# Performance work log

Hardware: AMD Instinct MI355X
Metric: run time of the kernel (lower is better)

## Reference

```python
"""Two-layer hybrid decoder trunk (causal), all SEQ positions at once.

Layer 0 (even): RMSNorm -> ONE combined input projection whose columns are
partitioned between two parallel head groups:
  A: chunked gMLP spatial gating (16 channel groups, causal 128x128 position
     mixing inside each 128-position chunk), widened by a SiLU gate path,
  B: Mamba-2 SSD (32 heads x 64, 4 B/C groups, state 128, causal depthwise
     conv on x/B/C, chunked scan, SiLU-gated grouped RMSNorm),
  branch outputs concatenated -> ONE output projection -> residual add.
Layer 1 (odd): RMSNorm -> one projection to q1/q2, k1/k2, v and a SiLU gate ->
  differential attention (16 heads, ALiBi on both softmax maps, learned lambda,
  per-head RMSNorm * (1 - lambda_init)) -> gate -> output projection -> residual.
Final RMSNorm.

Input x: (BATCH, SEQ, D_MODEL) float32. Output: (BATCH, SEQ, D_MODEL).
"""
import math
import jax, jax.numpy as jnp
from jax import lax

D_MODEL = 2048
BATCH = 8
SEQ = 2048
DEPTH = 2

CHUNK = 128
NORM_EPS = 1e-5

GMLP_WIDTH = D_MODEL
GMLP_GROUPS = 16
GMLP_GROUP_DIM = GMLP_WIDTH // GMLP_GROUPS
SSD_WIDTH = D_MODEL
SSD_HEAD_DIM = 64
SSD_HEADS = SSD_WIDTH // SSD_HEAD_DIM
SSD_GROUPS = 4
SSD_STATE = 128
SSD_CONV = 4
SSD_BC_DIM = SSD_GROUPS * SSD_STATE
SSD_CONV_DIM = SSD_WIDTH + 2 * SSD_BC_DIM
EVEN_MIX = GMLP_WIDTH + SSD_WIDTH
EVEN_SPLITS = (2 * GMLP_WIDTH,
               3 * GMLP_WIDTH,
               3 * GMLP_WIDTH + SSD_WIDTH,
               3 * GMLP_WIDTH + SSD_WIDTH + SSD_CONV_DIM)
EVEN_IN = EVEN_SPLITS[-1] + SSD_HEADS

DIFF_HEADS = 16
DIFF_HEAD_DIM = 64
DIFF_V_DIM = 2 * DIFF_HEAD_DIM
DIFF_WIDTH = DIFF_HEADS * DIFF_V_DIM
ODD_IN = 4 * DIFF_WIDTH


def rms_norm(x, g):
    xf = x.astype(jnp.float32)
    y = xf * lax.rsqrt(jnp.mean(xf * xf, axis=-1, keepdims=True) + NORM_EPS)
    return (y * g.astype(jnp.float32)).astype(x.dtype)


def layer_norm(x, g, b):
    xf = x.astype(jnp.float32)
    mu = jnp.mean(xf, axis=-1, keepdims=True)
    var = jnp.mean(jnp.square(xf - mu), axis=-1, keepdims=True)
    y = (xf - mu) * lax.rsqrt(var + NORM_EPS)
    return (y * g.astype(jnp.float32) + b.astype(jnp.float32)).astype(x.dtype)


def gated_group_rms_norm(y, z, g, n_groups):
    yz = y.astype(jnp.float32) * jax.nn.silu(z.astype(jnp.float32))
    shp = yz.shape
    yz = yz.reshape(shp[:-1] + (n_groups, shp[-1] // n_groups))
    yz = yz * lax.rsqrt(jnp.mean(yz * yz, axis=-1, keepdims=True) + NORM_EPS)
    return (yz.reshape(shp) * g.astype(jnp.float32)).astype(z.dtype)


def causal_depthwise_conv(x, w, bias):
    k = w.shape[0]
    out = lax.conv_general_dilated(
        x, w[:, None, :].astype(x.dtype), window_strides=(1,),
        padding=((k - 1, 0),), dimension_numbers=('NWC', 'WIO', 'NWC'),
        feature_group_count=x.shape[-1])
    return out + bias.astype(x.dtype)


def ssd_chunked_scan(x, dt, a, bmat, cmat):
    """Mamba-2 SSD. x: (b,L,H,P); dt: (b,L,H) f32; a: (H,) f32 (negative);
    bmat, cmat: (b,L,G,N). Head h uses group h // (H // G). Returns (b,L,H,P) f32."""
    b, L, H, P = x.shape
    G, N = bmat.shape[2], bmat.shape[3]
    R = H // G
    nc = L // CHUNK
    xdt = (x.astype(jnp.float32) * dt[..., None]).reshape(b, nc, CHUNK, G, R, P)
    adt = (dt * a).reshape(b, nc, CHUNK, G, R)
    a_cum = jnp.cumsum(adt, axis=2)
    bm = bmat.astype(jnp.float32).reshape(b, nc, CHUNK, G, N)
    cm = cmat.astype(jnp.float32).reshape(b, nc, CHUNK, G, N)
    causal = jnp.tril(jnp.ones((CHUNK, CHUNK), dtype=bool))
    seg = a_cum[:, :, :, None] - a_cum[:, :, None, :]
    decay = jnp.exp(jnp.where(causal[None, None, :, :, None, None], seg, -jnp.inf))
    cb = jnp.einsum('bclgn,bcsgn->bclsg', cm, bm)
    y_diag = jnp.einsum('bclsg,bclsgr,bcsgrp->bclgrp', cb, decay, xdt)
    decay_to_end = jnp.exp(a_cum[:, :, -1:] - a_cum)
    states = jnp.einsum('bclgn,bclgr,bclgrp->bcgrpn', bm, decay_to_end, xdt)
    chunk_decay = jnp.exp(a_cum[:, :, -1])

    def step(carry, inp):
        st, dec = inp
        return carry * dec[..., None, None] + st, carry

    init = jnp.zeros((b, G, R, P, N), jnp.float32)
    _, prev = lax.scan(step, init, (jnp.moveaxis(states, 1, 0), jnp.moveaxis(chunk_decay, 1, 0)))
    prev = jnp.moveaxis(prev, 0, 1)
    y_off = jnp.einsum('bclgn,bcgrpn,bclgr->bclgrp', cm, prev, jnp.exp(a_cum))
    return (y_diag + y_off).reshape(b, L, H, P)


def even_layer(x, norm_g, w_in, gmlp_ln_g, gmlp_ln_b, spatial_w, spatial_b,
               conv_w, conv_b, dt_bias, a_log, d_skip, ssm_norm_g, w_out):
    b, L, _ = x.shape
    h = rms_norm(x, norm_g)
    proj = h @ w_in.astype(h.dtype)
    uv, z_a, z_b, xbc, dt_raw = jnp.split(proj, list(EVEN_SPLITS), axis=-1)

    u, v = jnp.split(jax.nn.gelu(uv), 2, axis=-1)
    v = layer_norm(v, gmlp_ln_g, gmlp_ln_b)
    nc = L // CHUNK
    v = v.reshape(b, nc, CHUNK, GMLP_GROUPS, GMLP_GROUP_DIM)
    causal = jnp.tril(jnp.ones((CHUNK, CHUNK), dtype=bool))
    w_s = jnp.where(causal[None], spatial_w, 0).astype(v.dtype)
    v_mix = jnp.einsum('gts,bnsgc->bntgc', w_s, v) + spatial_b.T.astype(v.dtype)[None, None, :, :, None]
    y_a = u * v_mix.reshape(b, L, GMLP_WIDTH) * jax.nn.silu(z_a)

    xbc = jax.nn.silu(causal_depthwise_conv(xbc, conv_w, conv_b))
    xs, bmat, cmat = jnp.split(xbc, [SSD_WIDTH, SSD_WIDTH + SSD_BC_DIM], axis=-1)
    xs = xs.reshape(b, L, SSD_HEADS, SSD_HEAD_DIM)
    bmat = bmat.reshape(b, L, SSD_GROUPS, SSD_STATE)
    cmat = cmat.reshape(b, L, SSD_GROUPS, SSD_STATE)
    dt = jax.nn.softplus(dt_raw.astype(jnp.float32) + dt_bias.astype(jnp.float32))
    a = -jnp.exp(a_log.astype(jnp.float32))
    y = ssd_chunked_scan(xs, dt, a, bmat, cmat) + d_skip.astype(jnp.float32)[:, None] * xs.astype(jnp.float32)
    y_b = gated_group_rms_norm(y.reshape(b, L, SSD_WIDTH), z_b, ssm_norm_g, SSD_GROUPS)

    y_cat = jnp.concatenate([y_a, y_b.astype(y_a.dtype)], axis=-1)
    return x + (y_cat @ w_out.astype(y_cat.dtype)).astype(x.dtype)


def odd_layer(x, norm_g, w_in, lambda_q1, lambda_k1, lambda_q2, lambda_k2,
              subln_g, w_out, layer_idx):
    b, L, _ = x.shape
    h = rms_norm(x, norm_g)
    proj = h @ w_in.astype(h.dtype)
    q, k, v, gate = jnp.split(proj, 4, axis=-1)
    q = q.reshape(b, L, DIFF_HEADS, 2, DIFF_HEAD_DIM).transpose(0, 2, 3, 1, 4)
    k = k.reshape(b, L, DIFF_HEADS, 2, DIFF_HEAD_DIM).transpose(0, 2, 3, 1, 4)
    v = v.reshape(b, L, DIFF_HEADS, DIFF_V_DIM).transpose(0, 2, 1, 3)

    lambda_init = 0.8 - 0.6 * math.exp(-0.3 * layer_idx)
    lam = (jnp.exp(jnp.sum(lambda_q1.astype(jnp.float32) * lambda_k1.astype(jnp.float32)))
           - jnp.exp(jnp.sum(lambda_q2.astype(jnp.float32) * lambda_k2.astype(jnp.float32)))
           + lambda_init)
    slopes = 2.0 ** (-8.0 * (jnp.arange(DIFF_HEADS, dtype=jnp.float32) + 1.0) / DIFF_HEADS)
    scale = DIFF_HEAD_DIM ** -0.5

    outs = []
    for i in range(L // CHUNK):
        n_k = (i + 1) * CHUNK
        q_blk = q[:, :, :, i * CHUNK:n_k]
        s = jnp.einsum('bhiqd,bhikd->bhiqk', q_blk, k[:, :, :, :n_k]).astype(jnp.float32) * scale
        q_pos = i * CHUNK + jnp.arange(CHUNK)
        dist = (q_pos[:, None] - jnp.arange(n_k)[None, :]).astype(jnp.float32)
        s = s - slopes[:, None, None, None] * dist
        s = jnp.where(dist >= 0, s, -jnp.inf)
        p = jax.nn.softmax(s, axis=-1)
        attn = p[:, :, 0] - lam * p[:, :, 1]
        outs.append(jnp.einsum('bhqk,bhkv->bhqv', attn.astype(v.dtype), v[:, :, :n_k]))
    o = jnp.concatenate(outs, axis=2)
    o = rms_norm(o, subln_g) * (1.0 - lambda_init)
    o = o.transpose(0, 2, 1, 3).reshape(b, L, DIFF_WIDTH) * jax.nn.silu(gate)
    return x + (o @ w_out.astype(o.dtype)).astype(x.dtype)


def setup_inputs(seed: int = 0) -> dict:
    key = jax.random.key(seed)
    ks = jax.random.split(key, 24)
    f32 = jnp.float32
    nrm = lambda k, shp, s: jax.random.normal(k, shp, f32) * s
    x = jax.random.normal(ks[0], (BATCH, SEQ, D_MODEL), f32)
    causal = jnp.tril(jnp.ones((CHUNK, CHUNK), f32))
    dt = jnp.exp(jax.random.uniform(ks[9], (SSD_HEADS,), f32) * (math.log(0.1) - math.log(0.001)) + math.log(0.001))
    return {
        "x": x,
        "l0_norm_g": 1.0 + nrm(ks[1], (D_MODEL,), 0.02),
        "l0_w_in": nrm(ks[2], (D_MODEL, EVEN_IN), D_MODEL ** -0.5),
        "l0_gmlp_ln_g": 1.0 + nrm(ks[3], (GMLP_WIDTH,), 0.02),
        "l0_gmlp_ln_b": nrm(ks[4], (GMLP_WIDTH,), 0.02),
        "l0_spatial_w": nrm(ks[5], (GMLP_GROUPS, CHUNK, CHUNK), 1.0) * causal * lax.rsqrt(jnp.arange(1, CHUNK + 1, dtype=f32))[:, None],
        "l0_spatial_b": 1.0 + nrm(ks[6], (GMLP_GROUPS, CHUNK), 0.1),
        "l0_conv_w": nrm(ks[7], (SSD_CONV, SSD_CONV_DIM), SSD_CONV ** -0.5),
        "l0_conv_b": nrm(ks[8], (SSD_CONV_DIM,), 0.02),
        "l0_dt_bias": dt + jnp.log(-jnp.expm1(-dt)),
        "l0_a_log": jnp.log(jax.random.uniform(ks[10], (SSD_HEADS,), f32, 1.0, 16.0)),
        "l0_d_skip": 1.0 + nrm(ks[11], (SSD_HEADS,), 0.1),
        "l0_ssm_norm_g": 1.0 + nrm(ks[12], (SSD_WIDTH,), 0.02),
        "l0_w_out": nrm(ks[13], (EVEN_MIX, D_MODEL), EVEN_MIX ** -0.5),
        "l1_norm_g": 1.0 + nrm(ks[14], (D_MODEL,), 0.02),
        "l1_w_in": nrm(ks[15], (D_MODEL, ODD_IN), D_MODEL ** -0.5),
        "l1_lambda_q1": nrm(ks[16], (DIFF_HEAD_DIM,), 0.1),
        "l1_lambda_k1": nrm(ks[17], (DIFF_HEAD_DIM,), 0.1),
        "l1_lambda_q2": nrm(ks[18], (DIFF_HEAD_DIM,), 0.1),
        "l1_lambda_k2": nrm(ks[19], (DIFF_HEAD_DIM,), 0.1),
        "l1_subln_g": 1.0 + nrm(ks[20], (DIFF_V_DIM,), 0.02),
        "l1_w_out": nrm(ks[21], (DIFF_WIDTH, D_MODEL), DIFF_WIDTH ** -0.5),
        "final_norm_g": 1.0 + nrm(ks[22], (D_MODEL,), 0.02),
    }


def reference(x, l0_norm_g, l0_w_in, l0_gmlp_ln_g, l0_gmlp_ln_b, l0_spatial_w,
              l0_spatial_b, l0_conv_w, l0_conv_b, l0_dt_bias, l0_a_log, l0_d_skip,
              l0_ssm_norm_g, l0_w_out, l1_norm_g, l1_w_in, l1_lambda_q1,
              l1_lambda_k1, l1_lambda_q2, l1_lambda_k2, l1_subln_g, l1_w_out,
              final_norm_g):
    for layer in range(DEPTH):
        if layer % 2 == 0:
            x = even_layer(x, l0_norm_g, l0_w_in, l0_gmlp_ln_g, l0_gmlp_ln_b,
                           l0_spatial_w, l0_spatial_b, l0_conv_w, l0_conv_b,
                           l0_dt_bias, l0_a_log, l0_d_skip, l0_ssm_norm_g, l0_w_out)
        else:
            x = odd_layer(x, l1_norm_g, l1_w_in, l1_lambda_q1, l1_lambda_k1,
                          l1_lambda_q2, l1_lambda_k2, l1_subln_g, l1_w_out, layer)
    return rms_norm(x, final_norm_g)
```

## Files before the change

### kernel.hip

```cpp
#include <hip/hip_runtime.h>
#include <hip/hip_cooperative_groups.h>
#include <cstdio>
#include <cstdint>
#include <cmath>
namespace cg = cooperative_groups;
namespace pg8 {
#define PG8_LAS __attribute__((address_space(3)))
typedef unsigned short bf16_t;
typedef short bf16x8 __attribute__((ext_vector_type(8)));
typedef float f32x4 __attribute__((ext_vector_type(4)));
typedef unsigned u32x4 __attribute__((ext_vector_type(4)));
constexpr int BM = 256, BK = 64, HALF = 128, HTB = HALF * BK * 2  , STAGE_BYTES = 8 * HTB, NXCD = 8, WGM = 8;

__host__ __device__ __forceinline__ int lds_byte(int r, int c) { const int st = (r >> 4) * 2 + (c >> 5), rr = r & 15, cc = c & 31, ob = rr * 64 + cc * 2; return st * 1024 + (ob ^ (((ob >> 9) & 1) << 5)); }
__host__ __device__ __forceinline__ void stage_rc(int b, int& R, int& C) { const int st = b / 1024, sb = b % 1024, swz = sb ^ (((sb >> 9) & 1) << 5); R = (st >> 1) * 16 + swz / 64; C = (st & 1) * 32 + (swz % 64) / 2; }
__host__ __device__ __forceinline__ int perm32(int rho) { const int n = rho >> 4, i = rho & 15; return 8 * (i >> 2) + 4 * n + (i & 3); }

struct Unit { int pm, pn; };
struct Gemm { const bf16_t* A; const bf16_t* Bt; int M, N, K; };

struct StaticOrder {
    int nM, nN, nwg, G, c;
    __host__ __device__ void init(int M, int N, int G_, int c_) { nM = M / BM; nN = N / BM; nwg = nM * nN; G = G_; c = c_; }
    __host__ __device__ bool next(int i, Unit& u) const {
// ... 67 lines not shown
            const char* a1 = cA + (size_t)(t + 1) * kstep;
            const char* a2 = last ? nA : cA + (size_t)(t + 2) * kstep; const char* b2 = last ? nB : cB + (size_t)(t + 2) * kstep;
            const char* a3 = a2 + kstep; const char* b3 = b2 + kstep;
            if (last && has_next) S.a_ready(nxt);
            if constexpr (SP2) {
            PG8_LDB(B0, 0, 0); PG8_LDB(B1, 0, 1); PG8_SCHED; PG8_LDA(At, 0, 0); PG8_STAGE(PG8_SA(1, 1), a1 + hstep, voffA);
            PG8_WAIT_V(8); PG8_WAIT_L(0); PG8_BAR; PG8_MMA(0, 0, At, B0); PG8_MMA(0, 1, At, B1); PG8_BAR; PG8_SCHED;
            PG8_LDA(At, 0, 1); PG8_STAGE(PG8_SB(0, 0), b2, voffB); PG8_STAGE(PG8_SB(0, 1), b2 + hstep, voffB); PG8_STAGE(PG8_SA(0, 0), a2, voffA);
            PG8_WAIT_V(8); PG8_WAIT_L(0); PG8_BAR; PG8_MMA(1, 0, At, B0); PG8_MMA(1, 1, At, B1); PG8_BAR; PG8_SCHED;
            PG8_LDB(B0, 1, 0); PG8_LDB(B1, 1, 1); PG8_SCHED; PG8_LDA(At, 1, 0); PG8_STAGE(PG8_SA(0, 1), a2 + hstep, voffA);
            PG8_WAIT_V(8); PG8_WAIT_L(0); PG8_BAR; PG8_MMA(0, 0, At, B0); PG8_MMA(0, 1, At, B1); PG8_BAR; PG8_SCHED;
            PG8_LDA(At, 1, 1); PG8_STAGE(PG8_SB(1, 0), b3, voffB); PG8_STAGE(PG8_SB(1, 1), b3 + hstep, voffB); PG8_STAGE(PG8_SA(1, 0), a3, voffA);
            PG8_WAIT_V(8); PG8_WAIT_L(0); PG8_BAR; PG8_MMA(1, 0, At, B0); PG8_MMA(1, 1, At, B1); PG8_BAR; PG8_SCHED;
            } else {
            PG8_LDB(B0, 0, 0); PG8_SCHED; PG8_LDA(At, 0, 0); PG8_STAGE(PG8_SA(1, 1), a1 + hstep, voffA);
            PG8_WAIT_L(8); PG8_BAR; PG8_WAIT_L(0); PG8_MMA(0, 0, At, B0); PG8_BAR; PG8_SCHED;
            PG8_LDB(B1, 0, 1); PG8_STAGE(PG8_SB(0, 0), b2, voffB);
            PG8_BAR; PG8_WAIT_L(0); PG8_MMA(0, 1, At, B1); PG8_BAR;
            PG8_LDA(At, 0, 1); PG8_STAGE(PG8_SA(0, 0), a2, voffA);
            PG8_BAR; PG8_WAIT_L(0); PG8_MMA(1, 0, At, B0); PG8_BAR; PG8_SCHED;
            PG8_STAGE(PG8_SB(0, 1), b2 + hstep, voffB);
            PG8_WAIT_V(6); PG8_BAR; PG8_MMA(1, 1, At, B1); PG8_BAR;
            PG8_LDB(B0, 1, 0); PG8_SCHED; PG8_LDA(At, 1, 0); PG8_STAGE(PG8_SA(0, 1), a2 + hstep, voffA);
            PG8_WAIT_L(8); PG8_BAR; PG8_WAIT_L(0); PG8_MMA(0, 0, At, B0); PG8_BAR; PG8_SCHED;
            PG8_LDB(B1, 1, 1); PG8_STAGE(PG8_SB(1, 0), b3, voffB);
            PG8_BAR; PG8_WAIT_L(0); PG8_MMA(0, 1, At, B1); PG8_BAR;
            PG8_LDA(At, 1, 1); PG8_STAGE(PG8_SA(1, 0), a3, voffA);
            PG8_BAR; PG8_WAIT_L(0); PG8_MMA(1, 0, At, B0); PG8_BAR; PG8_SCHED;
            PG8_STAGE(PG8_SB(1, 1), b3 + hstep, voffB);
            PG8_WAIT_V(6); PG8_BAR; PG8_MMA(1, 1, At, B1); PG8_BAR;
            }
        }
        if constexpr (ALIGN_EPI) { if (wr == 0) PG8_BAR; }
        if constexpr (!Epi::AFTER_DRAIN) { E(acc, cur, wr, wc, fr, fq); S.done(cur); }
        if (!has_next) break;
#pragma unroll
        for (int a = 0; a < 2; ++a)
#pragma unroll
            for (int b = 0; b < 2; ++b)
#pragma unroll
                for (int m = 0; m < 4; ++m)
#pragma unroll
                    for (int n = 0; n < 2; ++n) acc[a][b][m][n] = (f32x4){0.f, 0.f, 0.f, 0.f};
        cur = nxt; cA = nA; cB = nB; ++ui;
        if constexpr (ALIGN_EPI) { if (wr == 1) PG8_BAR; }
    }
    PG8_WAIT_V(0);
    if constexpr (!ALIGN_EPI) { if (wr == 0) PG8_BAR; }
    PG8_BAR;
    if constexpr (Epi::AFTER_DRAIN) { E.fused(acc, cur, wr, wc, fr, fq, lds, wid, lane); S.done(cur); }
#undef PG8_SA
#undef PG8_SB
#undef PG8_STAGE
#undef PG8_LDA
#undef PG8_LDB
#undef PG8_MMA
#undef PG8_WAIT_V
#undef PG8_WAIT_L
#undef PG8_BAR
#undef PG8_SCHED
}
}

#define LAS __attribute__((address_space(3)))
typedef unsigned short bf16;
typedef unsigned u32x4 __attribute__((ext_vector_type(4)));
typedef unsigned u32x2 __attribute__((ext_vector_type(2)));
typedef float f32x4 __attribute__((ext_vector_type(4)));
typedef float f32x16 __attribute__((ext_vector_type(16)));
typedef short bf16x8 __attribute__((ext_vector_type(8)));
typedef short v4i16_t __attribute__((ext_vector_type(4)));

constexpr int M = 16384, DM = 2048, SEQ = 2048, NBATCH = 8, NCH = 16;
constexpr int N0P = 11264, N0R = 11296;
constexpr float EPS = 1e-5f;
constexpr float LOG2E = 1.4426950408889634f;
constexpr float QSCALE = 0.125f * LOG2E;
constexpr float LAMBDA_INIT = 0.35550906f;
constexpr size_t MiB = 1u << 20;
constexpr size_t WS_ST0 = 0, WS_ST1 = 128 * 1024, WS_ST2 = 192 * 1024, WS_CD = 256 * 1024, WS_LAM = 300 * 1024;
constexpr size_t WS_RS0 = 320 * 1024;
constexpr size_t WS_DT = 1 * MiB, WS_WSP = 3 * MiB, WS_W0IN = 4 * MiB, WS_W0OUT = 49 * MiB, WS_W1IN = 65 * MiB, WS_W1OUT = 97 * MiB;
constexpr size_t WS_YCAT = 105 * MiB, WS_ZA = 233 * MiB, WS_V = 297 * MiB, WS_H0 = 361 * MiB, WS_XT = 425 * MiB, WS_CN = 489 * MiB, WS_END = 505 * MiB;
constexpr size_t WS_Q = WS_YCAT, WS_K = WS_YCAT + 64 * MiB, WS_X1 = WS_ZA, WS_STATES = WS_V, WS_VT = WS_H0, WS_X1B = WS_H0, WS_O = WS_ZA, WS_VV = WS_XT, WS_X2B = WS_YCAT;
constexpr size_t DO_XBC = 0, DO_BN = 96 * MiB, DO_BT = 112 * MiB, DO_PREV = 0, DO_G = 0;
constexpr int LDS_BYTES = 147456;
constexpr int ST_BOFF = 4096;
constexpr int GM_UOFF = 128 * 272, GM_ZOFF = 2 * 128 * 272, GM_WOFF = 3 * 128 * 272;
static_assert(4 * 128 * 272 <= LDS_BYTES - 512, "gMLP LDS map");

__device__ __forceinline__ unsigned pk2(float lo, float hi) {
    typedef float f2 __attribute__((ext_vector_type(2))); typedef __bf16 b2 __attribute__((ext_vector_type(2)));
    f2 v = {lo, hi}; b2 b = __builtin_convertvector(v, b2); return __builtin_bit_cast(unsigned, b);
}
__device__ __forceinline__ float bflo(unsigned u) { return __uint_as_float(u << 16); }
__device__ __forceinline__ float bfhi(unsigned u) { return __uint_as_float(u & 0xffff0000u); }
__device__ __forceinline__ void unpack8(u32x4 r, float* f) { f[0] = bflo(r.x); f[1] = bfhi(r.x); f[2] = bflo(r.y); f[3] = bfhi(r.y); f[4] = bflo(r.z); f[5] = bfhi(r.z); f[6] = bflo(r.w); f[7] = bfhi(r.w); }
__device__ __forceinline__ u32x4 pack8(const float* f) { u32x4 o; o.x = pk2(f[0], f[1]); o.y = pk2(f[2], f[3]); o.z = pk2(f[4], f[5]); o.w = pk2(f[6], f[7]); return o; }
__device__ __forceinline__ float fexp2(float x) { return __builtin_amdgcn_exp2f(x); }
__device__ __forceinline__ float gelu_f(float x) { const float z = 1.5957691216057308f * (x + 0.044715f * x * x * x); return x * __builtin_amdgcn_rcpf(1.0f + __expf(-z)); }
__device__ __forceinline__ float silu_f(float x) { return x * __builtin_amdgcn_rcpf(1.0f + __expf(-x)); }
__device__ __forceinline__ int crow(int r, int h) { return (r & 3) + 8 * (r >> 2) + 4 * h; }
__device__ __forceinline__ f32x16 mfma32(bf16x8 a, bf16x8 b, f32x16 c) { return __builtin_amdgcn_mfma_f32_32x32x16_bf16(a, b, c, 0, 0, 0); }
__device__ __forceinline__ bf16x8 ld_frag16(const bf16* p) { return __builtin_bit_cast(bf16x8, *(const u32x4*)p); }
__device__ __forceinline__ bf16x8 ld_frag8x2(const bf16* p) { const u32x2 lo = *(const u32x2*)p, hi = *(const u32x2*)(p + 8); u32x4 v; v.x = lo.x; v.y = lo.y; v.z = hi.x; v.w = hi.y; return __builtin_bit_cast(bf16x8, v); }
__device__ __forceinline__ bf16x8 pack_frag(const f32x16& x, int s) {
    u32x4 v; v.x = pk2(x[8 * s], x[8 * s + 1]); v.y = pk2(x[8 * s + 2], x[8 * s + 3]); v.z = pk2(x[8 * s + 4], x[8 * s + 5]); v.w = pk2(x[8 * s + 6], x[8 * s + 7]); return __builtin_bit_cast(bf16x8, v);
}
__device__ __forceinline__ float wave_sum(float v) {
#pragma unroll
    for (int o = 1; o < 64; o <<= 1) v += __shfl_xor(v, o);
    return v;
}
#define LDS_WAIT() asm volatile("s_waitcnt lgkmcnt(0)" ::: "memory")
__device__ __forceinline__ void atomic_addf(float* p, float v) { __hip_atomic_fetch_add(p, v, __ATOMIC_RELAXED, __HIP_MEMORY_SCOPE_AGENT); }

struct Params { const float* in[23]; float* out; unsigned char* ws; };
constexpr int PTAB_OFF = LDS_BYTES - 512;
__device__ __forceinline__ unsigned long long ptab_get(int i) {
    const unsigned long long v = ((const LAS unsigned long long*)(PTAB_OFF))[i];
    const unsigned lo = __builtin_amdgcn_readfirstlane((unsigned)v), hi = __builtin_amdgcn_readfirstlane((unsigned)(v >> 32));
    return ((unsigned long long)hi << 32) | lo;
}
struct PT {
    struct InTab { __device__ __forceinline__ const float* operator[](int i) const { return (const float*)(const __attribute__((address_space(1))) float*)ptab_get(i); } } in;
    float* out; unsigned char* ws;
    __device__ __forceinline__ PT() { out = (float*)(__attribute__((address_space(1))) float*)ptab_get(23); ws = (unsigned char*)(__attribute__((address_space(1))) unsigned char*)ptab_get(24); }
};

template <int ACT>
__device__ __forceinline__ void epi_tile_bf16(const f32x4 (&acc)[2][2][4][2], bf16* base, int pitch, int col0, int row0, float sc) {
#pragma unroll
    for (int ai = 0; ai < 2; ++ai)
#pragma unroll
        for (int m = 0; m < 4; ++m) {
            bf16* rowp = base + (size_t)(row0 + ai * 128 + m * 16) * pitch + col0;
#pragma unroll
            for (int bj = 0; bj < 2; ++bj) {
                float v[8];
#pragma unroll
                for (int j = 0; j < 4; ++j) { v[j] = acc[ai][bj][m][0][j]; v[4 + j] = acc[ai][bj][m][1][j]; }
#pragma unroll
                for (int j = 0; j < 8; ++j) { if (ACT == 1) v[j] = gelu_f(v[j]); else if (ACT == 2) v[j] = silu_f(v[j]); else if (ACT == 3) v[j] *= sc; }
                *(u32x4*)(rowp + bj * 128) = pack8(v);
            }
        }
}

struct EpiIn0 {
    static constexpr bool PERM = true, AFTER_DRAIN = false;
    bf16 *ycat, *vbuf, *za, *xbc; float* stats0;
    __device__ __forceinline__ void operator()(const f32x4 (&acc)[2][2][4][2], const pg8::Unit& u, int wr, int wc, int fr, int fq) const {
        const int pn = u.pn, row0 = u.pm * 256 + wr * 64 + fr, cl = wc * 32 + 8 * fq;
        if (pn < 8) { epi_tile_bf16<1>(acc, ycat, 4096, pn * 256 + cl, row0, 1.f); }
        else if (pn < 16) {
#pragma unroll
            for (int ai = 0; ai < 2; ++ai)
#pragma unroll
                for (int m = 0; m < 4; ++m) {
                    const int row = row0 + ai * 128 + m * 16;
                    bf16* rowp = vbuf + (size_t)row * 2048 + (pn - 8) * 256 + cl;
                    float s = 0.f, ss = 0.f;
#pragma unroll
                    for (int bj = 0; bj < 2; ++bj) {
                        float v[8];
#pragma unroll
                        for (int j = 0; j < 4; ++j) { v[j] = gelu_f(acc[ai][bj][m][0][j]); v[4 + j] = gelu_f(acc[ai][bj][m][1][j]); }
#pragma unroll
                        for (int j = 0; j < 8; ++j) { s += v[j]; ss += v[j] * v[j]; }
                        *(u32x4*)(rowp + bj * 128) = pack8(v);
                    }
                    s += __shfl_xor(s, 16); s += __shfl_xor(s, 32); ss += __shfl_xor(ss, 16); ss += __shfl_xor(ss, 32);
                    if (fq == 0) { atomic_addf(stats0 + 2 * row, s); atomic_addf(stats0 + 2 * row + 1, ss); }
                }
        }
        else if (pn < 24) { epi_tile_bf16<2>(acc, za, 2048, (pn - 16) * 256 + cl, row0, 1.f); }
        else if (pn < 32) { epi_tile_bf16<2>(acc, ycat, 4096, 2048 + (pn - 24) * 256 + cl, row0, 1.f); }
        else { epi_tile_bf16<0>(acc, xbc, 3072, (pn - 32) * 256 + cl, row0, 1.f); }
    }
};

__device__ __forceinline__ void dt_tasks(const PT& p, LAS unsigned char* lds, int lane, int wave) {
    unsigned char* ws = p.ws; const bf16* H0 = (const bf16*)(ws + WS_H0); const bf16* Wdt = (const bf16*)(ws + WS_W0IN) + (size_t)11264 * 2048; float* DT = (float*)(ws + WS_DT);
    const int r32 = lane & 31, h = lane >> 5, kq = wave & 3;
    for (int base = blockIdx.x * 2; base < 512; base += gridDim.x * 2) {
        const int task = base + (wave >> 2);
        const bf16* ap = Wdt + (size_t)r32 * 2048 + 512 * kq + 8 * h; const bf16* bp = H0 + (size_t)(task * 32 + r32) * 2048 + 512 * kq + 8 * h;
        f32x16 acc;
#pragma unroll
        for (int i = 0; i < 16; ++i) acc[i] = 0.f;
#pragma unroll 8
        for (int st = 0; st < 32; ++st) acc = mfma32(ld_frag16(ap + 16 * st), ld_frag16(bp + 16 * st), acc);
        LAS float* part = (LAS float*)lds + wave * 1024;
        __syncthreads();
        if (kq != 0) {
#pragma unroll
            for (int i = 0; i < 16; ++i) part[i * 64 + lane] = acc[i]; }
        __syncthreads();
        if (kq == 0) {
#pragma unroll
            for (int i = 0; i < 16; ++i) acc[i] += part[1024 + i * 64 + lane] + part[2048 + i * 64 + lane] + part[3072 + i * 64 + lane];
#pragma unroll
            for (int qd = 0; qd < 4; ++qd) {
                const int j0 = 8 * qd + 4 * h; const f32x4 bb = *(const f32x4*)(p.in[9] + j0); f32x4 v;
#pragma unroll
                for (int j = 0; j < 4; ++j) { const float x = acc[4 * qd + j] + bb[j]; v[j] = x > 20.f ? x : log1pf(__expf(x)); }
                *(f32x4*)(DT + (size_t)(task * 32 + r32) * 32 + j0) = v;
            }
        }
    }
}

template <int RMODE> struct EpiResT {
    static constexpr bool PERM = true, AFTER_DRAIN = false;
    const void* resid; float* outf; bf16* outb; float* stats; const float* rs0; const float* g0; const float* xf;
    __device__ __forceinline__ void operator()(const f32x4 (&acc)[2][2][4][2], const pg8::Unit& u, int wr, int wc, int fr, int fq) const {
        const int row0 = u.pm * 256 + wr * 64 + fr, col0 = u.pn * 256 + wc * 32 + 8 * fq;
        float gi[2][8]; unsigned gz = 0u;
        if (RMODE == 2) {
#pragma unroll
            for (int bj = 0; bj < 2; ++bj)
#pragma unroll
                for (int j = 0; j < 8; ++j) { const float g = g0[col0 + bj * 128 + j]; if (g == 0.f) gz |= 1u << (bj * 8 + j); gi[bj][j] = __builtin_amdgcn_rcpf(g); }
        }
#pragma unroll
        for (int ai = 0; ai < 2; ++ai)
#pragma unroll
            for (int m = 0; m < 4; ++m) {
                const int row = row0 + ai * 128 + m * 16; const size_t off = (size_t)row * 2048 + col0;
                float ss = 0.f, ri = 1.f;
                if (RMODE == 2) ri = __builtin_amdgcn_rcpf(rs0[row]);
#pragma unroll
                for (int bj = 0; bj < 2; ++bj) {
                    f32x4 r0, r1;
                    if (RMODE != 0) { float f[8]; unpack8(*(const u32x4*)((const bf16*)resid + off + bj * 128), f);
                        if (RMODE == 2) {
#pragma unroll
                            for (int j = 0; j < 8; ++j) f[j] *= ri * gi[bj][j];
                            if (gz != 0u) {
#pragma unroll
                                for (int j = 0; j < 8; ++j) if ((gz >> (bj * 8 + j)) & 1u) f[j] = xf[off + bj * 128 + j]; } }
                        r0 = (f32x4){f[0], f[1], f[2], f[3]}; r1 = (f32x4){f[4], f[5], f[6], f[7]}; }
                    else { r0 = *(const f32x4*)((const float*)resid + off + bj * 128); r1 = *(const f32x4*)((const float*)resid + off + bj * 128 + 4); }
                    r0 = r0 + acc[ai][bj][m][0]; r1 = r1 + acc[ai][bj][m][1];
                    if (outf) { *(f32x4*)(outf + off + bj * 128) = r0; *(f32x4*)(outf + off + bj * 128 + 4) = r1; }
                    ss += (r0[0] * r0[0] + r0[1] * r0[1]) + (r0[2] * r0[2] + r0[3] * r0[3]) + (r1[0] * r1[0] + r1[1] * r1[1]) + (r1[2] * r1[2] + r1[3] * r1[3]);
                    if (outb) { u32x4 w; w.x = pk2(r0[0], r0[1]); w.y = pk2(r0[2], r0[3]); w.z = pk2(r1[0], r1[1]); w.w = pk2(r1[2], r1[3]); *(u32x4*)(outb + off + bj * 128) = w; }
                }
                ss += __shfl_xor(ss, 16); ss += __shfl_xor(ss, 32);
                if (fq == 0) atomic_addf(stats + row, ss);
            }
    }
};

struct EpiIn1 {
    static constexpr bool PERM = true, AFTER_DRAIN = false;
    bf16 *q, *k, *v, *g; const float* stats1;
    __device__ __forceinline__ void operator()(const f32x4 (&acc)[2][2][4][2], const pg8::Unit& u, int wr, int wc, int fr, int fq) const {
        const int seg = u.pn >> 3, row0 = u.pm * 256 + wr * 64 + fr, col0 = (u.pn & 7) * 256 + wc * 32 + 8 * fq;
        bf16* base = seg == 0 ? q : (seg == 1 ? k : (seg == 2 ? v : g));
        const float sc = seg == 0 ? QSCALE : 1.f;
#pragma unroll
        for (int ai = 0; ai < 2; ++ai)
#pragma unroll
            for (int m = 0; m < 4; ++m) {
                const int row = row0 + ai * 128 + m * 16;
                const float rs = rsqrtf(stats1[row] * (1.f / 2048.f) + EPS) * sc;
                bf16* rowp = base + (size_t)row * 2048 + col0;
#pragma unroll
                for (int bj = 0; bj < 2; ++bj) {
                    float v8[8];
#pragma unroll
                    for (int j = 0; j < 4; ++j) { v8[j] = acc[ai][bj][m][0][j] * rs; v8[4 + j] = acc[ai][bj][m][1][j] * rs; }
                    if (seg == 3) {
#pragma unroll
                        for (int j = 0; j < 8; ++j) v8[j] = silu_f(v8[j]);
                    }
                    *(u32x4*)(rowp + bj * 128) = pack8(v8);
                }
            }
    }
};

__device__ __forceinline__ void transpose_item(const float* W, int K, int N, bf16* WT, int item, int lane, const float* kscale) {
    const int nblk = N / 32, kb = item / nblk, nb = item % nblk, kq = lane & 7, c4 = lane >> 3;
    const int k0 = 64 * kb + 8 * kq, n0 = 32 * nb + 4 * c4;
    f32x4 v[8];
#pragma unroll
    for (int i = 0; i < 8; ++i) v[i] = *(const f32x4*)(W + (size_t)(k0 + i) * N + n0);
    if (kscale) {
        const f32x4 g0 = *(const f32x4*)(kscale + k0), g1 = *(const f32x4*)(kscale + k0 + 4);
#pragma unroll
        for (int i = 0; i < 4; ++i) { v[i] = v[i] * g0[i]; v[4 + i] = v[4 + i] * g1[i]; }
    }
#pragma unroll
    for (int j = 0; j < 4; ++j) {
        u32x4 o; o.x = pk2(v[0][j], v[1][j]); o.y = pk2(v[2][j], v[3][j]); o.z = pk2(v[4][j], v[5][j]); o.w = pk2(v[6][j], v[7][j]);
        *(u32x4*)(WT + (size_t)(n0 + j) * K + k0) = o;
    }
}

__device__ __forceinline__ void phase0(const PT& p, LAS unsigned char* lds, int tid, int lane, int wave) {
    unsigned char* ws = p.ws;
    const int gw = blockIdx.x * 8 + wave, NGW = gridDim.x * 8;
    const int gt = blockIdx.x * 512 + tid, NGT = gridDim.x * 512;
    for (int i = gt; i < 65536; i += NGT) ((float*)(ws + WS_ST0))[i] = 0.f;
    constexpr int I0 = 32 * (N0R / 32), I1 = 64 * 64, I2 = 32 * 256, I3 = 32 * 64;
    for (int it = gw; it < I0 + I1 + I2 + I3; it += NGW) {
        int r = it;
        if (r < I0) { transpose_item(p.in[2], 2048, N0R, (bf16*)(ws + WS_W0IN), r, lane, nullptr); continue; } r -= I0;
        if (r < I1) { transpose_item(p.in[13], 4096, 2048, (bf16*)(ws + WS_W0OUT), r, lane, nullptr); continue; } r -= I1;
        if (r < I2) { transpose_item(p.in[15], 2048, 8192, (bf16*)(ws + WS_W1IN), r, lane, p.in[14]); continue; } r -= I2;
        transpose_item(p.in[21], 2048, 2048, (bf16*)(ws + WS_W1OUT), r, lane, nullptr);
    }
    for (int i = gt; i < 16 * 128 * 128 / 8; i += NGT) {
        const int e = i * 8, t = (e >> 7) & 127, s0 = e & 127; const float* src = p.in[5] + e; float v[8];
#pragma unroll
        for (int j = 0; j < 8; ++j) v[j] = (s0 + j <= t) ? src[j] : 0.f;
        ((u32x4*)(ws + WS_WSP))[i] = pack8(v);
    }
    const float* g0 = p.in[1]; bf16* H0 = (bf16*)(ws + WS_H0);
    for (int m = gw; m < M; m += NGW) {
        const f32x4* xr = (const f32x4*)(p.in[0] + (size_t)m * 2048) + lane; f32x4 v[8]; float s = 0.f;
#pragma unroll
        for (int j = 0; j < 8; ++j) { v[j] = xr[64 * j]; s += (v[j].x * v[j].x + v[j].y * v[j].y) + (v[j].z * v[j].z + v[j].w * v[j].w); }
        const float rs = rsqrtf(wave_sum(s) * (1.f / 2048.f) + EPS);
        if (lane == 0) ((float*)(ws + WS_RS0))[m] = rs;
        u32x2* o = (u32x2*)(H0 + (size_t)m * 2048) + lane;
#pragma unroll
        for (int j = 0; j < 8; ++j) { const f32x4 g = ((const f32x4*)g0)[lane + 64 * j]; u32x2 w; w.x = pk2(v[j].x * rs * g.x, v[j].y * rs * g.y); w.y = pk2(v[j].z * rs * g.z, v[j].w * rs * g.w); o[64 * j] = w; }
    }
}

__device__ __forceinline__ void phase_layout(const PT& p, int tid) {
    unsigned char* ws = p.ws; unsigned char* dob = (unsigned char*)p.out;
    const bf16* Vb = (const bf16*)(ws + WS_V); const float* st0 = (const float*)(ws + WS_ST0);
    const bf16* XBC = (const bf16*)(dob + DO_XBC);
    bf16 *vT = (bf16*)(ws + WS_VT), *xT = (bf16*)(ws + WS_XT), *Bn = (bf16*)(dob + DO_BN), *BT = (bf16*)(dob + DO_BT), *Cn = (bf16*)(ws + WS_CN);
    const int t = tid & 255, so = t >> 4, co = t & 15;
    for (int pi = blockIdx.x * 2 + (tid >> 8); pi < 128 * 24; pi += gridDim.x * 2) {
        const int bc = pi / 24, k = 16 + pi % 24; const int tok0 = bc * 128 + so * 8;
        float o[8][8];
        if (k < 16) {
            const int ch0 = k * 128 + co * 8;
            float g[8], bb[8];
#pragma unroll
            for (int j = 0; j < 8; ++j) { g[j] = p.in[3][ch0 + j]; bb[j] = p.in[4][ch0 + j]; }
#pragma unroll
            for (int i = 0; i < 8; ++i) {
                const int row = tok0 + i; float f[8]; unpack8(*(const u32x4*)(Vb + (size_t)row * 2048 + ch0), f);
                const float mu = st0[2 * row] * (1.f / 2048.f), var = st0[2 * row + 1] * (1.f / 2048.f) - mu * mu, rs = rsqrtf(fmaxf(var, 0.f) + EPS);
#pragma unroll
                for (int j = 0; j < 8; ++j) o[i][j] = (f[j] - mu) * rs * g[j] + bb[j];
            }
#pragma unroll
            for (int j = 0; j < 8; ++j) { float c8[8];
#pragma unroll
                for (int i = 0; i < 8; ++i) c8[i] = o[i][j];
                *(u32x4*)(vT + ((size_t)bc * 2048 + ch0 + j) * 128 + so * 8) = pack8(c8); }
        } else {
            const int sc0 = (k - 16) * 128 + co * 8;
            float cw[4][8], cb[8];
#pragma unroll
            for (int j = 0; j < 8; ++j) { cb[j] = p.in[8][sc0 + j];
#pragma unroll
                for (int kk = 0; kk < 4; ++kk) cw[kk][j] = p.in[7][kk * 3072 + sc0 + j]; }
            const int pos0 = (bc & 15) * 128 + so * 8;
            float xw[11][8];
#pragma unroll
            for (int ii = 0; ii < 11; ++ii) {
                if (pos0 - 3 + ii >= 0) unpack8(*(const u32x4*)(XBC + (size_t)(tok0 - 3 + ii) * 3072 + sc0), xw[ii]);
                else {
#pragma unroll
                    for (int j = 0; j < 8; ++j) xw[ii][j] = 0.f;
                }
            }
#pragma unroll
            for (int i = 0; i < 8; ++i)
#pragma unroll
                for (int j = 0; j < 8; ++j) { float a = cb[j];
#pragma unroll
                    for (int kk = 0; kk < 4; ++kk) a += cw[kk][j] * xw[i + kk][j];
                    o[i][j] = silu_f(a); }
            if (k < 32) {
#pragma unroll
                for (int j = 0; j < 8; ++j) { float c8[8];
#pragma unroll
                    for (int i = 0; i < 8; ++i) c8[i] = o[i][j];
                    *(u32x4*)(xT + ((size_t)bc * 2048 + sc0 + j) * 128 + so * 8) = pack8(c8); }
            } else if (k < 36) {
                const int n0 = sc0 - 2048;
#pragma unroll
                for (int i = 0; i < 8; ++i) *(u32x4*)(Bn + (size_t)(tok0 + i) * 512 + n0) = pack8(o[i]);
#pragma unroll
                for (int j = 0; j < 8; ++j) { float c8[8];
#pragma unroll
                    for (int i = 0; i < 8; ++i) c8[i] = o[i][j];
                    *(u32x4*)(BT + ((size_t)bc * 512 + n0 + j) * 128 + so * 8) = pack8(c8); }
            } else {
                const int n0 = sc0 - 2560;
#pragma unroll
                for (int i = 0; i < 8; ++i) *(u32x4*)(Cn + (size_t)(tok0 + i) * 512 + n0) = pack8(o[i]);
            }
        }
    }
}

__device__ __forceinline__ void chunk_cumsum(const float* DT, const float* a_log, int tok0, int hh, int lane, float& d0, float& d1, float& c0, float& c1, float& tot) {
    d0 = DT[(size_t)(tok0 + 2 * lane) * 32 + hh]; d1 = DT[(size_t)(tok0 + 2 * lane + 1) * 32 + hh];
    const float A = -__expf(a_log[hh]); const float x0 = d0 * A, x1 = d1 * A; float ps = x0 + x1;
#pragma unroll
    for (int o = 1; o < 64; o <<= 1) { const float t = __shfl_up(ps, o); if (lane >= o) ps += t; }
    c1 = ps; c0 = ps - x1; tot = __shfl(ps, 63);
}

__device__ __forceinline__ void phase_mix(const PT& p, LAS unsigned char* lds, int tid, int lane, int wave) {
    unsigned char* ws = p.ws; unsigned char* dob = (unsigned char*)p.out;
    const int r32 = lane & 31, h = lane >> 5;
    bf16* Ycat = (bf16*)(ws + WS_YCAT); const bf16* ZA = (const bf16*)(ws + WS_ZA); const bf16* Vb = (const bf16*)(ws + WS_V); const float* st0 = (const float*)(ws + WS_ST0); const bf16* Wsp = (const bf16*)(ws + WS_WSP);
    const bf16* xT = (const bf16*)(ws + WS_XT); const bf16* BT = (const bf16*)(dob + DO_BT); const float* DT = (const float*)(ws + WS_DT);
    bf16* ST = (bf16*)(ws + WS_STATES); float* CD = (float*)(ws + WS_CD);
    LAS float* wtab = (LAS float*)lds;
    constexpr int NG = 128 * 16, NS = NBATCH * 15 * 4;
    for (int it = blockIdx.x; it < NG + NS; it += gridDim.x) {
        if (it < NG) {
            const int bc = it >> 4, g = it & 15, cb = wave & 3, th = wave >> 2;
            const int ch0 = g * 128 + cb * 32;
            __syncthreads();
            {
                const int c16 = tid & 15; float lg[8], lb[8];
#pragma unroll
                for (int j = 0; j < 8; ++j) { lg[j] = p.in[3][g * 128 + 8 * c16 + j]; lb[j] = p.in[4][g * 128 + 8 * c16 + j]; }
#pragma unroll
                for (int i = 0; i < 4; ++i) {
                    const int row = (tid >> 4) + 32 * i; const size_t tokr = (size_t)bc * 128 + row;
                    float f[8]; unpack8(*(const u32x4*)(Vb + tokr * 2048 + g * 128 + 8 * c16), f);
                    const float mu = st0[2 * tokr] * (1.f / 2048.f), var = st0[2 * tokr + 1] * (1.f / 2048.f) - mu * mu, rs = rsqrtf(fmaxf(var, 0.f) + EPS);
#pragma unroll
                    for (int j = 0; j < 8; ++j) f[j] = (f[j] - mu) * rs * lg[j] + lb[j];
                    *(LAS u32x4*)(lds + row * 272 + 16 * c16) = pack8(f);
                    *(LAS u32x4*)(lds + GM_UOFF + row * 272 + 16 * c16) = *(const u32x4*)(Ycat + tokr * 4096 + g * 128 + 8 * c16);
                    *(LAS u32x4*)(lds + GM_ZOFF + row * 272 + 16 * c16) = *(const u32x4*)(ZA + tokr * 2048 + g * 128 + 8 * c16);
                    *(LAS u32x4*)(lds + GM_WOFF + row * 272 + 16 * c16) = *(const u32x4*)(Wsp + ((size_t)g * 128 + row) * 128 + 8 * c16);
                }
            }
            __syncthreads();
            const LAS unsigned char* ap = lds + (8 * h + ((lane & 15) >> 2)) * 272 + (cb * 32 + 16 * ((lane >> 4) & 1)) * 2 + (lane & 3) * 8;
            f32x16 acc[2];
#pragma unroll
            for (int i = 0; i < 16; ++i) { acc[0][i] = 0.f; acc[1][i] = 0.f; }
#pragma unroll
            for (int st = 0; st < 8; ++st) {
                const v4i16_t lo = __builtin_amdgcn_ds_read_tr16_b64_v4i16((LAS v4i16_t*)(ap + 16 * st * 272)), hi = __builtin_amdgcn_ds_read_tr16_b64_v4i16((LAS v4i16_t*)(ap + (16 * st + 4) * 272));
                const bf16x8 a = {lo[0], lo[1], lo[2], lo[3], hi[0], hi[1], hi[2], hi[3]};
#pragma unroll
                for (int t2 = 0; t2 < 2; ++t2) { const int tb = 2 * th + t2;
                    if (st < 2 * (tb + 1)) { const bf16x8 b = __builtin_bit_cast(bf16x8, *(const LAS u32x4*)(lds + GM_WOFF + (tb * 32 + r32) * 272 + (16 * st + 8 * h) * 2)); acc[t2] = mfma32(a, b, acc[t2]); } }
                __builtin_amdgcn_sched_barrier(0);
            }
#pragma unroll
            for (int t2 = 0; t2 < 2; ++t2) {
                const int t = (2 * th + t2) * 32 + r32; const float sb = p.in[6][g * 128 + t];
#pragma unroll
                for (int qd = 0; qd < 4; ++qd) {
                    const int cl = cb * 32 + 8 * qd + 4 * h;
                    LAS u32x2* up = (LAS u32x2*)(lds + GM_UOFF + t * 272 + cl * 2); const u32x2 uu = *up, zz = *(const LAS u32x2*)(lds + GM_ZOFF + t * 272 + cl * 2);
                    const float y0 = bflo(uu.x) * (acc[t2][4 * qd] + sb) * bflo(zz.x), y1 = bfhi(uu.x) * (acc[t2][4 * qd + 1] + sb) * bfhi(zz.x);
                    const float y2 = bflo(uu.y) * (acc[t2][4 * qd + 2] + sb) * bflo(zz.y), y3 = bfhi(uu.y) * (acc[t2][4 * qd + 3] + sb) * bfhi(zz.y);
                    u32x2 w; w.x = pk2(y0, y1); w.y = pk2(y2, y3); *up = w;
                }
            }
            __syncthreads();
            { const int c16 = tid & 15;
#pragma unroll
              for (int i = 0; i < 4; ++i) { const int row = (tid >> 4) + 32 * i; *(u32x4*)(Ycat + ((size_t)bc * 128 + row) * 4096 + g * 128 + 8 * c16) = *(const LAS u32x4*)(lds + GM_UOFF + row * 272 + 16 * c16); } }
        } else {
            const int id = it - NG, b = id / 60, c = (id / 4) % 15, grp = id & 3; const int bc = b * 16 + c, tok0 = bc * 128;
            __syncthreads();
            { const int hh = grp * 8 + wave; float d0, d1, c0, c1, tot; chunk_cumsum(DT, p.in[10], tok0, hh, lane, d0, d1, c0, c1, tot);
              wtab[wave * 128 + 2 * lane] = d0 * __expf(tot - c0); wtab[wave * 128 + 2 * lane + 1] = d1 * __expf(tot - c1);
              if (lane == 0) CD[bc * 32 + hh] = __expf(tot); }
#pragma unroll
            for (int i = 0; i < 4; ++i) { const int pid = tid + 512 * i, row = pid >> 4, c16 = pid & 15;
                *(LAS u32x4*)(lds + ST_BOFF + row * 272 + 16 * c16) = *(const u32x4*)(BT + ((size_t)bc * 512 + grp * 128 + row) * 128 + 8 * c16); }
            __syncthreads();
#pragma unroll 1
            for (int tk = 0; tk < 2; ++tk) {
                const int r = (wave >> 1) + 4 * tk, pb = wave & 1, hh = grp * 8 + r;
                const bf16* ap = xT + ((size_t)bc * 2048 + hh * 64 + pb * 32 + r32) * 128 + 8 * h;
                const LAS unsigned char* bp = lds + ST_BOFF + r32 * 272 + 16 * h;
                f32x16 acc[4];
#pragma unroll
                for (int nb = 0; nb < 4; ++nb)
#pragma unroll
                    for (int i = 0; i < 16; ++i) acc[nb][i] = 0.f;
#pragma unroll
                for (int st = 0; st < 8; ++st) {
                    float f[8]; unpack8(*(const u32x4*)(ap + 16 * st), f);
                    const f32x4 w0 = *(const LAS f32x4*)(wtab + r * 128 + 16 * st + 8 * h), w1 = *(const LAS f32x4*)(wtab + r * 128 + 16 * st + 8 * h + 4);
                    f[0] *= w0.x; f[1] *= w0.y; f[2] *= w0.z; f[3] *= w0.w; f[4] *= w1.x; f[5] *= w1.y; f[6] *= w1.z; f[7] *= w1.w;
                    const bf16x8 a = __builtin_bit_cast(bf16x8, pack8(f));
#pragma unroll
                    for (int nb = 0; nb < 4; ++nb) { const bf16x8 bfr = __builtin_bit_cast(bf16x8, *(const LAS u32x4*)(bp + nb * 32 * 272 + 32 * st)); acc[nb] = mfma32(a, bfr, acc[nb]); }
                    __builtin_amdgcn_sched_barrier(0);
                }
                bf16* sp = ST + ((size_t)(bc * 32 + hh) * 64 + pb * 32) * 128;
#pragma unroll
                for (int nb = 0; nb < 4; ++nb)
#pragma unroll
                    for (int i = 0; i < 16; ++i) sp[(size_t)crow(i, h) * 128 + nb * 32 + r32] = (bf16)(pk2(acc[nb][i], 0.f) & 0xffffu);
            }
        }
    }
}

__device__ __forceinline__ void phase_scan(const PT& p, int tid) {
    unsigned char* ws = p.ws; const bf16* ST = (const bf16*)(ws + WS_STATES); const float* CD = (const float*)(ws + WS_CD); bf16* PV = (bf16*)((unsigned char*)p.out + DO_PREV);
    for (int id = blockIdx.x * 512 + tid; id < NBATCH * 32 * 64 * 16; id += gridDim.x * 512) {
        const int b = id >> 15, rem = id & 32767, hh = rem >> 10;
        float run[8];
#pragma unroll
        for (int j = 0; j < 8; ++j) run[j] = 0.f;
#pragma unroll
        for (int c = 0; c < 16; ++c) {
            const size_t off = ((size_t)(b * 16 + c) * 32 * 64 * 16 + rem) * 8;
            *(u32x4*)(PV + off) = pack8(run);
            if (c < 15) { float s[8]; unpack8(*(const u32x4*)(ST + off), s); const float cd = CD[(b * 16 + c) * 32 + hh];
#pragma unroll
                for (int j = 0; j < 8; ++j) run[j] = run[j] * cd + s[j]; }
        }
    }
}

constexpr int SY_TILE = 9728, SY_TP = 1040;
static_assert(SY_TILE + 128 * SY_TP <= PTAB_OFF, "ssd_y LDS map");
__device__ __forceinline__ void phase_ssd_y(const PT& p, LAS unsigned char* lds, int tid, int lane, int wave) {
    unsigned char* ws = p.ws; unsigned char* dob = (unsigned char*)p.out;
    const int r32 = lane & 31, h = lane >> 5;
    bf16* Ycat = (bf16*)(ws + WS_YCAT); const bf16* xT = (const bf16*)(ws + WS_XT); const bf16* Bn = (const bf16*)(dob + DO_BN); const bf16* Cn = (const bf16*)(ws + WS_CN);
    const bf16* PV = (const bf16*)(dob + DO_PREV); const float* DT = (const float*)(ws + WS_DT);
    LAS float* acum = (LAS float*)lds; LAS float* dtt = acum + 1024; LAS float* ssqp = dtt + 1024; LAS float* rsT = ssqp + 256;
    LAS unsigned char* tile = lds + SY_TILE;
    for (int it = blockIdx.x; it < 128 * 4; it += gridDim.x) {
        const int bc = it >> 2, grp = it & 3, tok0 = bc * 128;
        __syncthreads();
        { const int hh = grp * 8 + wave; float d0, d1, c0, c1, tot; chunk_cumsum(DT, p.in[10], tok0, hh, lane, d0, d1, c0, c1, tot);
          acum[wave * 128 + 2 * lane] = c0; acum[wave * 128 + 2 * lane + 1] = c1; dtt[wave * 128 + 2 * lane] = d0; dtt[wave * 128 + 2 * lane + 1] = d1; }
#pragma unroll 4
        for (int i = 0; i < 16; ++i) { const int pid = tid + 512 * i, row = pid >> 6, c8 = pid & 63;
            *(LAS u32x4*)(tile + row * SY_TP + 16 * c8) = *(const u32x4*)(Ycat + ((size_t)tok0 + row) * 4096 + 2048 + grp * 512 + 8 * c8); }
        __syncthreads();
        const int pb = wave >> 2, lb = wave & 3, l = lb * 32 + r32; const size_t tok = (size_t)tok0 + l;
        bf16x8 cf[8];
#pragma unroll
        for (int st = 0; st < 8; ++st) cf[st] = ld_frag16(Cn + tok * 512 + grp * 128 + 16 * st + 8 * h);
        f32x16 X[4];
#pragma unroll
        for (int sb = 0; sb < 4; ++sb) {
#pragma unroll
            for (int i = 0; i < 16; ++i) X[sb][i] = 0.f;
            if (sb <= lb) {
#pragma unroll
                for (int st = 0; st < 8; ++st) X[sb] = mfma32(ld_frag16(Bn + ((size_t)tok0 + sb * 32 + r32) * 512 + grp * 128 + 16 * st + 8 * h), cf[st], X[sb]);
            }
        }
        float ssq = 0.f;
#pragma unroll 2
        for (int r = 0; r < 8; ++r) {
            const int hh = grp * 8 + r;
            f32x16 acc;
#pragma unroll
            for (int i = 0; i < 16; ++i) acc[i] = 0.f;
            const bf16* pp = PV + ((size_t)(bc * 32 + hh) * 64 + pb * 32 + r32) * 128 + 8 * h;
#pragma unroll
            for (int st = 0; st < 8; ++st) acc = mfma32(ld_frag16(pp + 16 * st), cf[st], acc);
            const float al = acum[r * 128 + l]; const float el = __expf(al); const float dsk = p.in[11][hh];
#pragma unroll
            for (int i = 0; i < 16; ++i) acc[i] *= el;
            const bf16* xrow = xT + ((size_t)bc * 2048 + hh * 64 + pb * 32 + r32) * 128 + 4 * h;
#pragma unroll
            for (int sb = 0; sb < 4; ++sb) {
                if (sb <= lb) {
                    f32x16 mm;
#pragma unroll
                    for (int qd = 0; qd < 4; ++qd) {
                        const int s0 = sb * 32 + 8 * qd + 4 * h;
                        const f32x4 as = *(const LAS f32x4*)(acum + r * 128 + s0), ds = *(const LAS f32x4*)(dtt + r * 128 + s0);
#pragma unroll
                        for (int j = 0; j < 4; ++j) { const float v = X[sb][4 * qd + j] * __expf(al - as[j]) * ds[j]; mm[4 * qd + j] = (s0 + j < l) ? v : ((s0 + j == l) ? v + dsk : 0.f); }
                    }
#pragma unroll
                    for (int s2 = 0; s2 < 2; ++s2) acc = mfma32(ld_frag8x2(xrow + sb * 32 + 16 * s2), pack_frag(mm, s2), acc);
                }
            }
#pragma unroll
            for (int qd = 0; qd < 4; ++qd) {
                LAS u32x2* yp = (LAS u32x2*)(tile + l * SY_TP + (r * 64 + pb * 32 + 8 * qd + 4 * h) * 2); const u32x2 zz = *yp;
                const float y0 = acc[4 * qd] * bflo(zz.x), y1 = acc[4 * qd + 1] * bfhi(zz.x);
                const float y2 = acc[4 * qd + 2] * bflo(zz.y), y3 = acc[4 * qd + 3] * bfhi(zz.y);
                ssq += (y0 * y0 + y1 * y1) + (y2 * y2 + y3 * y3);
                u32x2 w; w.x = pk2(y0, y1); w.y = pk2(y2, y3); *yp = w;
            }
        }
        ssq += __shfl_xor(ssq, 32);
        if (h == 0) ssqp[pb * 128 + l] = ssq;
        __syncthreads();
        if (pb == 0 && h == 0) rsT[l] = rsqrtf((ssqp[l] + ssqp[128 + l]) * (1.f / 512.f) + EPS);
        __syncthreads();
#pragma unroll 4
        for (int i = 0; i < 16; ++i) { const int pid = tid + 512 * i, row = pid >> 6, c8 = pid & 63; const int ch = grp * 512 + 8 * c8;
            float f[8]; unpack8(*(const LAS u32x4*)(tile + row * SY_TP + 16 * c8), f);
            const float rs = rsT[row]; const f32x4 g0 = *(const f32x4*)(p.in[12] + ch), g1 = *(const f32x4*)(p.in[12] + ch + 4);
            f[0] *= rs * g0.x; f[1] *= rs * g0.y; f[2] *= rs * g0.z; f[3] *= rs * g0.w; f[4] *= rs * g1.x; f[5] *= rs * g1.y; f[6] *= rs * g1.z; f[7] *= rs * g1.w;
            *(u32x4*)(Ycat + ((size_t)tok0 + row) * 4096 + 2048 + ch) = pack8(f); }
    }
}

constexpr int AK_PITCH = 272, AV_PITCH = 272, A_KOFF = 0, A_VOFF = 128 * AK_PITCH, A_STAGE = A_VOFF + 128 * AV_PITCH;
static_assert(2 * A_STAGE <= PTAB_OFF && 4 * 16384 <= A_STAGE, "attention LDS map");
__device__ __forceinline__ float max3f(float a, float b, float c) { return fmaxf(fmaxf(a, b), c); }
__device__ __forceinline__ void attn_unit(const PT& p, LAS unsigned char* lds, int tid, int lane, int wave, int b, int hd, int qb, float lam) {
// ... 320 lines not shown
```

Before: 2.324 ms.

## Interleave gMLP u and gate weight columns to fuse gating into projection epilogue

Reorders the rows of the transposed layer-0 input weight so that each 256-column output tile holds 128 gelu(u) columns next to their matching 128 SiLU-gate columns. The epilogue can then multiply gelu(u)*silu(z) in registers and write one product to ycat. This removes the separate za buffer write and its later reload into LDS in the spatial-gating stage. The v columns are shifted to tiles 16-23 to make room. The cost is a more complex column mapping inside the one-time weight transpose.

```diff
diff --git a/kernel.hip b/kernel.hip
--- a/kernel.hip
+++ b/kernel.hip
@@ -243,14 +243,24 @@
     bf16 *ycat, *vbuf, *za, *xbc; float* stats0;
     __device__ __forceinline__ void operator()(const f32x4 (&acc)[2][2][4][2], const pg8::Unit& u, int wr, int wc, int fr, int fq) const {
         const int pn = u.pn, row0 = u.pm * 256 + wr * 64 + fr, cl = wc * 32 + 8 * fq;
-        if (pn < 8) { epi_tile_bf16<1>(acc, ycat, 4096, pn * 256 + cl, row0, 1.f); }
-        else if (pn < 16) {
+        if (pn < 16) {
+#pragma unroll
+            for (int ai = 0; ai < 2; ++ai)
+#pragma unroll
+                for (int m = 0; m < 4; ++m) {
+                    const int row = row0 + ai * 128 + m * 16; float v[8];
+#pragma unroll
+                    for (int j = 0; j < 4; ++j) { v[j] = gelu_f(acc[ai][0][m][0][j]) * silu_f(acc[ai][1][m][0][j]); v[4 + j] = gelu_f(acc[ai][0][m][1][j]) * silu_f(acc[ai][1][m][1][j]); }
+                    *(u32x4*)(ycat + (size_t)row * 4096 + pn * 128 + cl) = pack8(v);
+                }
+        }
+        else if (pn < 24) {
 #pragma unroll
             for (int ai = 0; ai < 2; ++ai)
 #pragma unroll
                 for (int m = 0; m < 4; ++m) {
                     const int row = row0 + ai * 128 + m * 16;
-                    bf16* rowp = vbuf + (size_t)row * 2048 + (pn - 8) * 256 + cl;
+                    bf16* rowp = vbuf + (size_t)row * 2048 + (pn - 16) * 256 + cl;
                     float s = 0.f, ss = 0.f;
 #pragma unroll
                     for (int bj = 0; bj < 2; ++bj) {
@@ -265,7 +275,6 @@
                     if (fq == 0) { atomic_addf(stats0 + 2 * row, s); atomic_addf(stats0 + 2 * row + 1, ss); }
                 }
         }
-        else if (pn < 24) { epi_tile_bf16<2>(acc, za, 2048, (pn - 16) * 256 + cl, row0, 1.f); }
         else if (pn < 32) { epi_tile_bf16<2>(acc, ycat, 4096, 2048 + (pn - 24) * 256 + cl, row0, 1.f); }
         else { epi_tile_bf16<0>(acc, xbc, 3072, (pn - 32) * 256 + cl, row0, 1.f); }
     }
@@ -373,7 +382,8 @@
     }
 };
 
-__device__ __forceinline__ void transpose_item(const float* W, int K, int N, bf16* WT, int item, int lane, const float* kscale) {
+__device__ __forceinline__ int w0in_row(int n) { return n < 2048 ? ((n >> 7) << 8) + (n & 127) : (n < 4096 ? n + 2048 : (n < 6144 ? (((n - 4096) >> 7) << 8) + 128 + ((n - 4096) & 127) : n)); }
+template <bool MAP0> __device__ __forceinline__ void transpose_item(const float* W, int K, int N, bf16* WT, int item, int lane, const float* kscale) {
     const int nblk = N / 32, kb = item / nblk, nb = item % nblk, kq = lane & 7, c4 = lane >> 3;
     const int k0 = 64 * kb + 8 * kq, n0 = 32 * nb + 4 * c4;
     f32x4 v[8];
@@ -387,7 +397,7 @@
 #pragma unroll
     for (int j = 0; j < 4; ++j) {
         u32x4 o; o.x = pk2(v[0][j], v[1][j]); o.y = pk2(v[2][j], v[3][j]); o.z = pk2(v[4][j], v[5][j]); o.w = pk2(v[6][j], v[7][j]);
-        *(u32x4*)(WT + (size_t)(n0 + j) * K + k0) = o;
+        *(u32x4*)(WT + (size_t)((MAP0 ? w0in_row(n0) : n0) + j) * K + k0) = o;
     }
 }
 
@@ -399,10 +409,10 @@
     constexpr int I0 = 32 * (N0R / 32), I1 = 64 * 64, I2 = 32 * 256, I3 = 32 * 64;
     for (int it = gw; it < I0 + I1 + I2 + I3; it += NGW) {
         int r = it;
-        if (r < I0) { transpose_item(p.in[2], 2048, N0R, (bf16*)(ws + WS_W0IN), r, lane, nullptr); continue; } r -= I0;
-        if (r < I1) { transpose_item(p.in[13], 4096, 2048, (bf16*)(ws + WS_W0OUT), r, lane, nullptr); continue; } r -= I1;
-        if (r < I2) { transpose_item(p.in[15], 2048, 8192, (bf16*)(ws + WS_W1IN), r, lane, p.in[14]); continue; } r -= I2;
-        transpose_item(p.in[21], 2048, 2048, (bf16*)(ws + WS_W1OUT), r, lane, nullptr);
+        if (r < I0) { transpose_item<true>(p.in[2], 2048, N0R, (bf16*)(ws + WS_W0IN), r, lane, nullptr); continue; } r -= I0;
+        if (r < I1) { transpose_item<false>(p.in[13], 4096, 2048, (bf16*)(ws + WS_W0OUT), r, lane, nullptr); continue; } r -= I1;
+        if (r < I2) { transpose_item<false>(p.in[15], 2048, 8192, (bf16*)(ws + WS_W1IN), r, lane, p.in[14]); continue; } r -= I2;
+        transpose_item<false>(p.in[21], 2048, 2048, (bf16*)(ws + WS_W1OUT), r, lane, nullptr);
     }
     for (int i = gt; i < 16 * 128 * 128 / 8; i += NGT) {
         const int e = i * 8, t = (e >> 7) & 127, s0 = e & 127; const float* src = p.in[5] + e; float v[8];
@@ -531,7 +541,6 @@
                     for (int j = 0; j < 8; ++j) f[j] = (f[j] - mu) * rs * lg[j] + lb[j];
                     *(LAS u32x4*)(lds + row * 272 + 16 * c16) = pack8(f);
                     *(LAS u32x4*)(lds + GM_UOFF + row * 272 + 16 * c16) = *(const u32x4*)(Ycat + tokr * 4096 + g * 128 + 8 * c16);
-                    *(LAS u32x4*)(lds + GM_ZOFF + row * 272 + 16 * c16) = *(const u32x4*)(ZA + tokr * 2048 + g * 128 + 8 * c16);
                     *(LAS u32x4*)(lds + GM_WOFF + row * 272 + 16 * c16) = *(const u32x4*)(Wsp + ((size_t)g * 128 + row) * 128 + 8 * c16);
                 }
             }
@@ -555,9 +564,9 @@
 #pragma unroll
                 for (int qd = 0; qd < 4; ++qd) {
                     const int cl = cb * 32 + 8 * qd + 4 * h;
-                    LAS u32x2* up = (LAS u32x2*)(lds + GM_UOFF + t * 272 + cl * 2); const u32x2 uu = *up, zz = *(const LAS u32x2*)(lds + GM_ZOFF + t * 272 + cl * 2);
-                    const float y0 = bflo(uu.x) * (acc[t2][4 * qd] + sb) * bflo(zz.x), y1 = bfhi(uu.x) * (acc[t2][4 * qd + 1] + sb) * bfhi(zz.x);
-                    const float y2 = bflo(uu.y) * (acc[t2][4 * qd + 2] + sb) * bflo(zz.y), y3 = bfhi(uu.y) * (acc[t2][4 * qd + 3] + sb) * bfhi(zz.y);
+                    LAS u32x2* up = (LAS u32x2*)(lds + GM_UOFF + t * 272 + cl * 2); const u32x2 uu = *up;
+                    const float y0 = bflo(uu.x) * (acc[t2][4 * qd] + sb), y1 = bfhi(uu.x) * (acc[t2][4 * qd + 1] + sb);
+                    const float y2 = bflo(uu.y) * (acc[t2][4 * qd + 2] + sb), y3 = bfhi(uu.y) * (acc[t2][4 * qd + 3] + sb);
                     u32x2 w; w.x = pk2(y0, y1); w.y = pk2(y2, y3); *up = w;
                 }
             }
```

Result: no change. 2.290 ms (-1.5%).
